# Optimization experiments

Measured on AMD Instinct MI355X. Metric: run time of the kernel, lower is better.

## Reference

```python
"""Hybrid bidirectional encoder trunk: DEPTH layers of parallel head-group token mixing
(differential attention | LongNet dilated sliding-window attention | 2-D neighbourhood attention)
followed by a gated conv-MLP, every sub-layer adaLN-modulated by a per-sequence vector c.

Inputs:  x (BATCH, SEQ, D_MODEL) float32, c (BATCH, D_MODEL) float32, plus per-layer parameters.
Output:  (BATCH, SEQ, D_MODEL) float32.
"""
import math
import jax, jax.numpy as jnp
from jax import lax
import numpy as np

D_MODEL = 1024
BATCH = 2
SEQ = 16384
DEPTH = 2

HEAD_DIM = 64
MIX_WIDTH = D_MODEL
N_HEADS_TOTAL = MIX_WIDTH // HEAD_DIM
N_HEADS_DIFF = N_HEADS_TOTAL // 4
N_HEADS_DIL = (N_HEADS_TOTAL - N_HEADS_DIFF) // 2
N_HEADS_NA = N_HEADS_TOTAL - N_HEADS_DIFF - N_HEADS_DIL
DIFF_QK_DIM = HEAD_DIM // 2
DIL_PATTERNS = ((128, 1), (512, 4), (2048, 16))
GRID_W = 64
NA_KH = 8
NA_KW = 16
D_FF = 2816
CONV_W = 3
ROPE_THETA = 10000.0
Q_BLOCK = 128
EPS = 1e-6
NEG = -1e30


def rms_norm(x, g):
    xf = x.astype(jnp.float32)
    y = xf * lax.rsqrt(jnp.mean(xf * xf, axis=-1, keepdims=True) + EPS)
    return y.astype(x.dtype) * g


def rope(x, pos):
    half = x.shape[-1] // 2
    inv = ROPE_THETA ** (-jnp.arange(half, dtype=jnp.float32) / half)
    ang = pos[..., None] * inv
    cos, sin = jnp.cos(ang), jnp.sin(ang)
    x1 = x[..., :half].astype(jnp.float32)
    x2 = x[..., half:].astype(jnp.float32)
    return jnp.concatenate([x1 * cos - x2 * sin, x2 * cos + x1 * sin], axis=-1).astype(x.dtype)


def diff_attention(q, k, v, diff_lambda, subln_g, layer_idx):
    B, H, S, _, DQK = q.shape
    DH = v.shape[-1]
    lam_init = 0.8 - 0.6 * math.exp(-0.3 * layer_idx)
    lq1, lk1, lq2, lk2 = diff_lambda[0], diff_lambda[1], diff_lambda[2], diff_lambda[3]
    lam = (jnp.exp(jnp.sum(lq1 * lk1).astype(jnp.float32))
           - jnp.exp(jnp.sum(lq2 * lk2).astype(jnp.float32)) + lam_init)
    scale = DQK ** -0.5
    n_blk = S // Q_BLOCK
    qb = q.reshape(B, H, n_blk, Q_BLOCK, 2, DQK).transpose(2, 0, 1, 3, 4, 5)

    def block(qi):
        s = jnp.einsum('bhqmd,bhkmd->bhmqk', qi, k).astype(jnp.float32) * scale
        p = jax.nn.softmax(s, axis=-1)
        a = p[:, :, 0] - lam * p[:, :, 1]
        return jnp.einsum('bhqk,bhkd->bhqd', a.astype(v.dtype), v)

    o = lax.map(block, qb)
    o = o.transpose(1, 2, 0, 3, 4).reshape(B, H, S, DH)
    return rms_norm(o, subln_g) * (1.0 - lam_init)


def banded_window_attention(q, k, v, r):
    lead = q.shape[:-2]
    L, DH = q.shape[-2:]
    n = -(-L // r)
    padl = [(0, 0)] * len(lead)
    qb = jnp.pad(q, padl + [(0, n * r - L), (0, 0)]).reshape(*lead, n, r, DH)

    def key_blocks(t):
        tp = jnp.pad(t, padl + [(r, (n + 1) * r - L), (0, 0)]).reshape(*lead, n + 2, r, DH)
        return jnp.concatenate([tp[..., :-2, :, :], tp[..., 1:-1, :, :], tp[..., 2:, :, :]], axis=-2)

    kb, vb = key_blocks(k), key_blocks(v)
    qi = jnp.arange(r)[:, None]
    kj = jnp.arange(3 * r)[None, :]
    key_pos = jnp.arange(n)[:, None, None] * r - r + kj
    mask = (kj >= qi) & (kj <= qi + 2 * r) & (key_pos >= 0) & (key_pos < L)
    s = jnp.einsum('...nqd,...nkd->...nqk', qb, kb).astype(jnp.float32) * (DH ** -0.5)
    s = jnp.where(mask, s, NEG)
    m = jnp.max(s, axis=-1, keepdims=True)
    p = jnp.exp(s - m)
    den = jnp.sum(p, axis=-1)
    o = jnp.einsum('...nqk,...nkd->...nqd', (p / den[..., None]).astype(v.dtype), vb)
    lse = m[..., 0] + jnp.log(den)
    return o.reshape(*lead, n * r, DH)[..., :L, :], lse.reshape(*lead, n * r)[..., :L]


def dilated_attention(q, k, v):
    B, H, S, DH = q.shape
    outs, lses = [], []
    for window, dil in DIL_PATTERNS:
        r = window // (2 * dil)
        L = S // dil

        def split(t):
            return t.reshape(B, H, L, dil, DH).transpose(0, 1, 3, 2, 4)

        o, lse = banded_window_attention(split(q), split(k), split(v), r)
        outs.append(o.transpose(0, 1, 3, 2, 4).reshape(B, H, S, DH))
        lses.append(lse.transpose(0, 1, 3, 2).reshape(B, H, S))
    w = jax.nn.softmax(jnp.stack(lses, axis=0), axis=0)
    out = jnp.sum(w[..., None] * jnp.stack(outs, axis=0).astype(jnp.float32), axis=0)
    return out.astype(q.dtype)


def neighborhood_attention(q, k, v, rpb):
    B, H, S, DH = q.shape
    rows = S // GRID_W
    kh = min(NA_KH, rows)
    kw = NA_KW
    qg = q.reshape(B, H, rows, GRID_W, DH)
    kg = k.reshape(B, H, rows, GRID_W, DH)
    vg = v.reshape(B, H, rows, GRID_W, DH)
    r = jnp.arange(rows)
    row_start = jnp.clip(r - kh // 2, 0, rows - kh)
    key_rows = row_start[:, None] + jnp.arange(kh)[None, :]
    kr = kg[:, :, key_rows]
    vr = vg[:, :, key_rows]
    col = jnp.arange(GRID_W)
    col_start = jnp.clip(col - kw // 2, 0, GRID_W - kw)
    col_mask = (col[None, :] >= col_start[:, None]) & (col[None, :] < col_start[:, None] + kw)
    dr = key_rows - r[:, None] + (NA_KH - 1)
    dc = jnp.clip(col[None, :] - col[:, None], -(kw - 1), kw - 1) + (NA_KW - 1)
    bias = rpb[:, dr[:, None, :, None], dc[None, :, None, :]]
    s = jnp.einsum('bhrqd,bhrjkd->bhrqjk', qg, kr).astype(jnp.float32) * (DH ** -0.5)
    s = s + bias[None].astype(jnp.float32)
    s = jnp.where(col_mask[:, None, :], s, NEG)
    p = jax.nn.softmax(s.reshape(B, H, rows, GRID_W, kh * GRID_W), axis=-1)
    o = jnp.einsum('bhrqn,bhrnd->bhrqd', p.astype(v.dtype), vr.reshape(B, H, rows, kh * GRID_W, DH))
    return o.reshape(B, H, S, DH)


def hybrid_mixer(h, w_in, diff_lambda, diff_subln, na_rpb, w_out, layer_idx):
    B, S, _ = h.shape
    proj = h @ w_in
    wa, wb, wc = N_HEADS_DIFF * HEAD_DIM, N_HEADS_DIL * HEAD_DIM, N_HEADS_NA * HEAD_DIM
    offs = np.cumsum([wa, wa, wa, wb, wb, wb, wc, wc, wc])[:-1].tolist()
    qa, ka, va, qb, kb, vb, qc, kc, vc = jnp.split(proj, offs, axis=-1)
    pos = jnp.arange(S, dtype=jnp.float32)

    def heads(t, n_h):
        return t.reshape(B, S, n_h, HEAD_DIM).transpose(0, 2, 1, 3)

    def diff_heads(t):
        return t.reshape(B, S, N_HEADS_DIFF, 2, DIFF_QK_DIM).transpose(0, 2, 1, 3, 4)

    def merge(o):
        return o.transpose(0, 2, 1, 3).reshape(B, S, -1)

    o_a = diff_attention(rope(diff_heads(qa), pos[:, None]), rope(diff_heads(ka), pos[:, None]),
                         heads(va, N_HEADS_DIFF), diff_lambda, diff_subln, layer_idx)
    o_b = dilated_attention(rope(heads(qb, N_HEADS_DIL), pos), rope(heads(kb, N_HEADS_DIL), pos),
                            heads(vb, N_HEADS_DIL))
    o_c = neighborhood_attention(heads(qc, N_HEADS_NA), heads(kc, N_HEADS_NA), heads(vc, N_HEADS_NA), na_rpb)
    o = jnp.concatenate([merge(o_a), merge(o_b), merge(o_c)], axis=-1)
    return o @ w_out


def conv_glu_ffn(h, w_up, conv_w, conv_b, w_down):
    S = h.shape[1]
    g, u = jnp.split(h @ w_up, 2, axis=-1)
    pad = CONV_W // 2
    gp = jnp.pad(g, ((0, 0), (pad, pad), (0, 0)))
    gc = conv_b
    for j in range(CONV_W):
        gc = gc + gp[:, j:j + S] * conv_w[j]
    return (jax.nn.silu(gc) * u) @ w_down


def setup_inputs(seed: int = 0) -> dict:
    key = jax.random.key(seed)
    ks = jax.random.split(key, 16)
    D = D_MODEL

    def nrm(k, shape, s):
        return jax.random.normal(k, shape, jnp.float32) * s

    return {
        "x": nrm(ks[0], (BATCH, SEQ, D), 1.0),
        "c": nrm(ks[1], (BATCH, D), 1.0),
        "w_ada": nrm(ks[2], (DEPTH, D, 6 * D), 0.5 * D ** -0.5),
        "b_ada": nrm(ks[3], (DEPTH, 6 * D), 0.02),
        "g_attn": 1.0 + nrm(ks[4], (DEPTH, D), 0.02),
        "w_in": nrm(ks[5], (DEPTH, D, 3 * MIX_WIDTH), D ** -0.5),
        "diff_lambda": nrm(ks[6], (DEPTH, 4, DIFF_QK_DIM), 0.1),
        "diff_subln": 1.0 + nrm(ks[7], (DEPTH, HEAD_DIM), 0.02),
        "na_rpb": nrm(ks[8], (DEPTH, N_HEADS_NA, 2 * NA_KH - 1, 2 * NA_KW - 1), 0.1),
        "w_out": nrm(ks[9], (DEPTH, MIX_WIDTH, D), MIX_WIDTH ** -0.5),
        "g_ffn": 1.0 + nrm(ks[10], (DEPTH, D), 0.02),
        "w_up": nrm(ks[11], (DEPTH, D, 2 * D_FF), D ** -0.5),
        "conv_w": nrm(ks[12], (DEPTH, CONV_W, D_FF), CONV_W ** -0.5),
        "conv_b": nrm(ks[13], (DEPTH, D_FF), 0.02),
        "w_down": nrm(ks[14], (DEPTH, D_FF, D), D_FF ** -0.5),
        "g_final": 1.0 + nrm(ks[15], (D,), 0.02),
    }


def reference(x, c, w_ada, b_ada, g_attn, w_in, diff_lambda, diff_subln, na_rpb, w_out,
              g_ffn, w_up, conv_w, conv_b, w_down, g_final):
    for l in range(DEPTH):
        mod = jax.nn.silu(c) @ w_ada[l] + b_ada[l]
        sh_a, sc_a, gt_a, sh_f, sc_f, gt_f = [m[:, None, :] for m in jnp.split(mod, 6, axis=-1)]
        h = rms_norm(x, g_attn[l]) * (1.0 + sc_a) + sh_a
        x = x + gt_a * hybrid_mixer(h, w_in[l], diff_lambda[l], diff_subln[l], na_rpb[l], w_out[l], l)
        h = rms_norm(x, g_ffn[l]) * (1.0 + sc_f) + sh_f
        x = x + gt_f * conv_glu_ffn(h, w_up[l], conv_w[l], conv_b[l], w_down[l])
    return rms_norm(x, g_final)
```

## Files before the change

kernel.hip:

```cpp
#include <hip/hip_runtime.h>
#include <hip/hip_cooperative_groups.h>
#include <cstdio>
#include <cstring>
#include <type_traits>
namespace cg = cooperative_groups;

#ifndef COOP
#define COOP 1
#endif

#define DI __device__ __forceinline__
#define LAS __attribute__((address_space(3)))
typedef unsigned short u16;
using bf16x8 = __attribute__((ext_vector_type(8))) short;
using s16x4  = __attribute__((ext_vector_type(4))) short;
using f32x16 = __attribute__((ext_vector_type(16))) float;
using f32x4  = __attribute__((ext_vector_type(4))) float;
typedef int v8i_t __attribute__((ext_vector_type(8)));
typedef __bf16 bf2_t __attribute__((ext_vector_type(2)));
typedef float f2_t __attribute__((ext_vector_type(2)));
#define MFMA32(a, b, c) __builtin_amdgcn_mfma_f32_32x32x16_bf16((a), (b), (c), 0, 0, 0)

constexpr int S = 16384, NTOK = 32768, DFF = 2816, NPROJ = 3072;
constexpr int NTHR = 512, NWAVE = 8;
// ... 94 lines not shown
      __builtin_amdgcn_fence(__ATOMIC_ACQUIRE, "agent");
      asm volatile("s_waitcnt vmcnt(0)" ::: "memory");
    }
  }
  __syncthreads();
}

DI int wmap_in(int np) {
  if (np >= 768 && np < 1536) { const int hb = np & ~63, w = np & 63, g = w >> 5, n = (w >> 4) & 1, i = w & 15; return hb + 16 * g + i + 32 * n; }
  return np;
}
DI int wmap_up(int np) {
  const int pn = np >> 8, w = np & 255, bj = w >> 7, q = w & 127;
  return bj ? (DFF + 128 * pn + q) : (128 * pn + q);
}

DI void phase_prep(KP p, float* smf) {
  const int tid = otid();
  if (blockIdx.x == 0 && tid < 64) p.kmax[tid] = 0u;
  constexpr int N_ADA = 192;
  constexpr int T_IN = 16 * 24, T_OUT = 16 * 8, T_UP = 16 * 44, T_DOWN = 44 * 8;
  constexpr int T_LAYER = T_IN + T_OUT + T_UP + T_DOWN;
  const int total = N_ADA + 2 * T_LAYER;
  for (int it = blockIdx.x; it < total; it += gridDim.x) {
    if (it < N_ADA) {
      const int l = it / 96, cgp = it % 96;
      float* sc = smf;
      float* red = smf + 2048;
      for (int i = tid; i < 2048; i += NTHR) { float v = p.c[i]; sc[i] = v / (1.f + __expf(-v)); }
      __syncthreads();
      const int kq = tid >> 6, cc = tid & 63, col = cgp * 64 + cc;
      const float* wp = p.w_ada + ((size_t)l * 1024 + kq * 128) * 6144 + col;
      float a0 = 0.f, a1 = 0.f;
#pragma unroll 8
      for (int k = 0; k < 128; ++k) { float w = wp[(size_t)k * 6144]; a0 += sc[kq * 128 + k] * w; a1 += sc[1024 + kq * 128 + k] * w; }
      red[(kq * 2 + 0) * 64 + cc] = a0; red[(kq * 2 + 1) * 64 + cc] = a1;
      __syncthreads();
      if (tid < 128) {
        const int b = tid >> 6, c2 = tid & 63;
        float s = 0.f;
#pragma unroll
        for (int q = 0; q < 8; ++q) s += red[(q * 2 + b) * 64 + c2];
        p.mod[(l * 2 + b) * 6144 + cgp * 64 + c2] = s + p.b_ada[l * 6144 + cgp * 64 + c2];
      }
    } else {
      int idx = it - N_ADA; const int l = idx / T_LAYER; int j = idx % T_LAYER;
      const float* W; u16* dst; int Kd, N, tk, tn, kind;
      if (j < T_IN) { W = p.w_in + (size_t)l * 1024 * 3072; dst = p.wt_in + (size_t)l * 3072 * 1024; Kd = 1024; N = 3072; tk = j / 24; tn = j % 24; kind = 0; }
      else if (j < T_IN + T_OUT) { j -= T_IN; W = p.w_out + (size_t)l * 1024 * 1024; dst = p.wt_out + (size_t)l * 1024 * 1024; Kd = 1024; N = 1024; tk = j / 8; tn = j % 8; kind = 1; }
      else if (j < T_IN + T_OUT + T_UP) { j -= T_IN + T_OUT; W = p.w_up + (size_t)l * 1024 * 5632; dst = p.wt_up + (size_t)l * 5632 * 1024; Kd = 1024; N = 5632; tk = j / 44; tn = j % 44; kind = 2; }
      else { j -= T_IN + T_OUT + T_UP; W = p.w_down + (size_t)l * 2816 * 1024; dst = p.wt_down + (size_t)l * 1024 * 2816; Kd = 2816; N = 1024; tk = j / 8; tn = j % 8; kind = 3; }
      const int hb = tid >> 8, t = tid & 255;
      const int k0 = tk * 64, n0 = (tn * 2 + hb) * 64;
      float* tile = smf + hb * (64 * 65);
      const int nn = t & 63;
      const int np = n0 + nn;
      const int srccol = (kind == 0) ? wmap_in(np) : (kind == 2) ? wmap_up(np) : np;
#pragma unroll 4
      for (int i = 0; i < 16; ++i) { const int kk = i * 4 + (t >> 6); tile[kk * 65 + nn] = W[(size_t)(k0 + kk) * N + srccol]; }
      __syncthreads();
      const int nrow = t >> 2, kc = (t & 3) * 16;
      unsigned pk[8];
#pragma unroll
      for (int q = 0; q < 8; ++q) pk[q] = pack2(tile[(kc + 2 * q) * 65 + nrow], tile[(kc + 2 * q + 1) * 65 + nrow]);
      uint4* dp = (uint4*)(dst + (size_t)(n0 + nrow) * Kd + k0 + kc);
      dp[0] = make_uint4(pk[0], pk[1], pk[2], pk[3]);
      dp[1] = make_uint4(pk[4], pk[5], pk[6], pk[7]);
    }
    __syncthreads();
  }
}

DI float wave_sum(float v) {
#pragma unroll
  for (int o = 32; o >= 1; o >>= 1) v += __shfl_xor(v, o);
  return v;
}

template <int MODE>
DI void phase_norm(const float* xin, const float* g, const float* modl, int sh_off, int sc_off, u16* hout, float* fout) {
  const int tid = otid(); const int lane = tid & 63, w = tid >> 6;
  for (int row = blockIdx.x * NWAVE + w; row < NTOK; row += gridDim.x * NWAVE) {
    const int b = row >> 14;
    const float4* xr = (const float4*)(xin + (size_t)row * 1024);
    float4 v[4];
#pragma unroll
    for (int i = 0; i < 4; ++i) v[i] = xr[lane + i * 64];
    float ss = 0.f;
#pragma unroll
    for (int i = 0; i < 4; ++i) ss += v[i].x * v[i].x + v[i].y * v[i].y + v[i].z * v[i].z + v[i].w * v[i].w;
    ss = wave_sum(ss);
    const float inv = rsqrtf(ss * (1.f / 1024.f) + 1e-6f);
// ... 152 lines not shown
      const int gcol0 = u.pn * 256 + bj * 128 + wc * 32;
      int mode; float scale = 1.f;
      if (gcol0 < 256) { mode = 1; scale = QSCALE_DIFF; }
      else if (gcol0 < 512) { mode = 1; }
      else if (gcol0 < 768) { mode = 0; }
      else if (gcol0 < 1152) { mode = 2; scale = QSCALE_64; }
      else if (gcol0 < 1536) { mode = 2; }
      else if (gcol0 < 1920) { mode = 0; }
      else if (gcol0 < 2304) { mode = 0; scale = QSCALE_64; }
      else { mode = 0; }
      f32x4 invv;
#pragma unroll
      for (int e = 0; e < 4; ++e) invv[e] = (mode == 1) ? i16[e] : i32v[e];
      int c1, c2;
      if (mode == 2) { const int hb = gcol0 & ~63, g = wc & 1; c1 = hb + 16 * g + 4 * fq; c2 = c1 + 32; }
      else { c1 = gcol0 + 4 * fq; c2 = c1 + 16; }
#pragma unroll
      for (int ai = 0; ai < 2; ++ai)
#pragma unroll
        for (int m = 0; m < 4; ++m) {
          const int row = u.pm * 256 + ai * 128 + wr * 64 + m * 16 + fr;
          f32x4 x1 = acc[ai][bj][m][0], x2 = acc[ai][bj][m][1];
          if (mode != 0) {
            const float pos = (float)(row & (S - 1));
#pragma unroll
            for (int e = 0; e < 4; ++e) {
              const float ang = __fmul_rn(pos, invv[e]);
              float sn, cs; sincos_big(ang, sn, cs);
              const float y1 = x1[e] * cs - x2[e] * sn, y2 = x2[e] * cs + x1[e] * sn;
              x1[e] = y1; x2[e] = y2;
            }
          }
          u16* dp = proj + (size_t)row * NPROJ;
          *(uint2*)(dp + c1) = make_uint2(pack2(x1[0] * scale, x1[1] * scale), pack2(x1[2] * scale, x1[3] * scale));
          *(uint2*)(dp + c2) = make_uint2(pack2(x2[0] * scale, x2[1] * scale), pack2(x2[2] * scale, x2[3] * scale));
          if (gcol0 >= 512 && gcol0 < 768) {
            const int hd = (gcol0 - 512) >> 6, d0 = (gcol0 & 63) + 4 * fq;
            unsigned char* vp = vt8 + ((size_t)((row >> 14) * 4 + hd) * 64 + d0) * S + (row & (S - 1));
            const int w1a = __builtin_amdgcn_cvt_pk_fp8_f32(x1[0], x1[1], 0, false), w1b = __builtin_amdgcn_cvt_pk_fp8_f32(x1[2], x1[3], 0, false);
            const int w2a = __builtin_amdgcn_cvt_pk_fp8_f32(x2[0], x2[1], 0, false), w2b = __builtin_amdgcn_cvt_pk_fp8_f32(x2[2], x2[3], 0, false);
            vp[0] = (unsigned char)(w1a & 0xff); vp[(size_t)S] = (unsigned char)((w1a >> 8) & 0xff); vp[(size_t)2 * S] = (unsigned char)(w1b & 0xff); vp[(size_t)3 * S] = (unsigned char)((w1b >> 8) & 0xff);
            unsigned char* vq = vp + (size_t)16 * S;
            vq[0] = (unsigned char)(w2a & 0xff); vq[(size_t)S] = (unsigned char)((w2a >> 8) & 0xff); vq[(size_t)2 * S] = (unsigned char)(w2b & 0xff); vq[(size_t)3 * S] = (unsigned char)((w2b >> 8) & 0xff);
          }
        }
    }
  }
};

struct EpiResid {
  const float* xold; float* xnew; const float* gate;
  DI void operator()(const f32x4 (&acc)[2][2][4][2], const pg8::Unit& u, int wr, int wc, int fr, int fq) const {
    const int b = (u.pm * 256) >> 14;
    const int col0 = u.pn * 256 + wc * 32 + 4 * fq;
    f32x4 gv[2][2];
#pragma unroll
    for (int bj = 0; bj < 2; ++bj)
#pragma unroll
      for (int n = 0; n < 2; ++n) gv[bj][n] = *(const f32x4*)(gate + b * 6144 + col0 + bj * 128 + n * 16);
#pragma unroll
    for (int ai = 0; ai < 2; ++ai)
#pragma unroll
      for (int m = 0; m < 4; ++m) {
        const size_t off = (size_t)(u.pm * 256 + ai * 128 + wr * 64 + m * 16 + fr) * 1024 + col0;
        f32x4 xo[2][2];
#pragma unroll
        for (int bj = 0; bj < 2; ++bj)
#pragma unroll
// ... 106 lines not shown
#pragma unroll
    for (int mb = 0; mb < 2; ++mb)
#pragma unroll
      for (int i = 0; i < 16; ++i) O[mb][i] *= alpha;
  }
#pragma unroll
  for (int sp = 0; sp < 2; ++sp) {
    unsigned q4[4];
#pragma unroll
    for (int q = 0; q < 4; ++q) {
      const float p0 = exp2_hw(sv[8 * sp + 2 * q] - m_run), p1 = exp2_hw(sv[8 * sp + 2 * q + 1] - m_run);
      l_run += p0; l_run += p1;
      q4[q] = pack2(p0, p1);
    }
    pk[sp] = __builtin_bit_cast(bf16x8, make_uint4(q4[0], q4[1], q4[2], q4[3]));
  }
}
DI void local_store_out(const f32x16 (&O)[2], float l_run, u16* op, int hh) {
  const float l = l_run + __shfl_xor(l_run, 32);
  const float il = 1.f / l;
#pragma unroll
  for (int mb = 0; mb < 2; ++mb)
#pragma unroll
    for (int g = 0; g < 4; ++g) {
      const int d = mb * 32 + 8 * g + 4 * hh;
      *(uint2*)(op + d) = make_uint2(pack2(O[mb][4 * g] * il, O[mb][4 * g + 1] * il), pack2(O[mb][4 * g + 2] * il, O[mb][4 * g + 3] * il));
    }
}

constexpr int KS_STRIDE = 72;
constexpr int KS_BUF = 64 * KS_STRIDE, VS_BUF = 64 * VROW;
DI void swin_attn_item(KP p, int item, u16* sm) {
  const int tid = otid(), lane = tid & 63, w = __builtin_amdgcn_readfirstlane(tid >> 6), r = lane & 31, hh = lane >> 5;
  u16* Ks = sm; u16* Vs = sm + 2 * KS_BUF;
  const int bhp = item >> 6, sub = item & 63;
  const int pat = bhp % 3, bh = bhp / 3, head = bh % 6, b = bh / 6;
  const int sh = 2 * pat, L = S >> sh;
  const int cls = sub >> (6 - sh), pb = sub & ((64 >> sh) - 1);
  const int P = pb * 256;
  const int qp = P + 32 * w + r, tq = cls + (qp << sh);
  const u16* prow = p.proj + (size_t)b * S * NPROJ;
  bf16x8 qf[4];
#pragma unroll
  for (int s = 0; s < 4; ++s) qf[s] = *(const bf16x8*)(prow + (size_t)tq * NPROJ + 768 + head * 64 + s * 16 + 8 * hh);
  f32x16 O[2];
#pragma unroll
  for (int mb = 0; mb < 2; ++mb)
#pragma unroll
    for (int i = 0; i < 16; ++i) O[mb][i] = 0.f;
  float m_run = -1e20f, l_run = 0.f;
  const int key0 = tid >> 3, ch = tid & 7;
  const u16* kg = prow + 1152 + head * 64 + ch * 8;
  auto gk = [&](int j) __attribute__((always_inline)) -> const u16* {
    int kp = P - 64 + 64 * j + key0; kp = kp < 0 ? 0 : (kp > L - 1 ? L - 1 : kp);
    return kg + (size_t)(cls + (kp << sh)) * NPROJ;
  };
  const uint4 k0 = *(const uint4*)gk(0), v0 = *(const uint4*)(gk(0) + 384), k1 = *(const uint4*)gk(1), v1 = *(const uint4*)(gk(1) + 384);
  const uint4 k2 = *(const uint4*)gk(2), v2 = *(const uint4*)(gk(2) + 384), k3 = *(const uint4*)gk(3), v3 = *(const uint4*)(gk(3) + 384);
  const uint4 k4 = *(const uint4*)gk(4), v4 = *(const uint4*)(gk(4) + 384), k5 = *(const uint4*)gk(5), v5 = *(const uint4*)(gk(5) + 384);
  auto lstore = [&](int buf, const uint4& kr, const uint4& vr) __attribute__((always_inline)) {
    *(uint4*)(Ks + buf * KS_BUF + key0 * KS_STRIDE + ch * 8) = kr;
    *(uint4*)(Vs + buf * VS_BUF + key0 * VROW + ch * 8) = vr;
  };
  lstore(0, k0, v0);
  __syncthreads();
  const int jlo = w >> 1;
#pragma unroll
  for (int j = 0; j < 6; ++j) {
    const int buf = j & 1;
    const bool half_only = (w & 1) ? (j == jlo) : (j == jlo + 2);
    if (j >= jlo && j <= jlo + 2 && !half_only) {
      f32x16 Sc[2];
#pragma unroll
      for (int i = 0; i < 16; ++i) { Sc[0][i] = 0.f; Sc[1][i] = 0.f; }
#pragma unroll
      for (int s = 0; s < 4; ++s)
#pragma unroll
        for (int h2 = 0; h2 < 2; ++h2) {
          const bf16x8 kf = *(const bf16x8*)(Ks + buf * KS_BUF + (h2 * 32 + r) * KS_STRIDE + s * 16 + 8 * hh);
          Sc[h2] = MFMA32(kf, qf[s], Sc[h2]);
        }
      const int dbase = (64 * j - 32 * w) + 4 * hh - r;
      const int kbase = P - 64 + 64 * j + 4 * hh;
      float sv[2][16];
#pragma unroll
      for (int h2 = 0; h2 < 2; ++h2)
#pragma unroll
        for (int i = 0; i < 16; ++i) {
          const int c = h2 * 32 + (i & 3) + 8 * (i >> 2);
          const bool valid = ((unsigned)(dbase + c) <= 128u) && ((unsigned)(kbase + c) < (unsigned)L);
          sv[h2][i] = valid ? Sc[h2][i] : NEGBIG;
        }
      bf16x8 pk[2][2];
      local_softmax_step(sv, m_run, l_run, O, pk);
#pragma unroll
      for (int h2 = 0; h2 < 2; ++h2)
#pragma unroll
        for (int sp = 0; sp < 2; ++sp)
#pragma unroll
          for (int mb = 0; mb < 2; ++mb) {
            const bf16x8 vf = v_frag_tr(Vs + buf * VS_BUF, h2 * 32, mb, sp, lane);
            O[mb] = MFMA32(vf, pk[h2][sp], O[mb]);
          }
    } else if (j >= jlo && j <= jlo + 2) {
      const int hs = (w & 1) * 32;
      f32x16 Sc;
#pragma unroll
      for (int i = 0; i < 16; ++i) Sc[i] = 0.f;
#pragma unroll
      for (int s = 0; s < 4; ++s) {
        const bf16x8 kf = *(const bf16x8*)(Ks + buf * KS_BUF + (hs + r) * KS_STRIDE + s * 16 + 8 * hh);
        Sc = MFMA32(kf, qf[s], Sc);
      }
      const int dbase = (64 * j - 32 * w) + hs + 4 * hh - r;
      const int kbase = P - 64 + 64 * j + hs + 4 * hh;
      float sv[16];
#pragma unroll
      for (int i = 0; i < 16; ++i) {
        const int c = (i & 3) + 8 * (i >> 2);
        const bool valid = ((unsigned)(dbase + c) <= 128u) && ((unsigned)(kbase + c) < (unsigned)L);
        sv[i] = valid ? Sc[i] : NEGBIG;
      }
      bf16x8 pk[2];
      local_softmax_step1(sv, m_run, l_run, O, pk);
#pragma unroll
      for (int sp = 0; sp < 2; ++sp)
#pragma unroll
        for (int mb = 0; mb < 2; ++mb) {
          const bf16x8 vf = v_frag_tr(Vs + buf * VS_BUF, hs, mb, sp, lane);
          O[mb] = MFMA32(vf, pk[sp], O[mb]);
        }
    }
    if (j == 0) lstore(1, k1, v1);
    if (j == 1) lstore(0, k2, v2);
    if (j == 2) lstore(1, k3, v3);
    if (j == 3) lstore(0, k4, v4);
    if (j == 4) lstore(1, k5, v5);
    __syncthreads();
  }
  const size_t orow = (size_t)pat * NTOK + (size_t)b * S + tq;
  const float l = l_run + __shfl_xor(l_run, 32);
  if (hh == 0) p.lse[orow * 6 + head] = m_run + __log2f(l);
  local_store_out(O, l_run, p.odil + orow * 384 + head * 64, hh);
}

DI void combine_dil(KP p) {
  const int tid = otid();
  for (int tc = blockIdx.x; tc < 256; tc += gridDim.x) {
#pragma unroll 1
    for (int idx = tid; idx < 128 * 48; idx += NTHR) {
      const int tok = tc * 128 + idx / 48, c8 = idx % 48, head = c8 >> 3;
      float ls[3], wgt[3];
#pragma unroll
      for (int q = 0; q < 3; ++q) ls[q] = p.lse[((size_t)q * NTOK + tok) * 6 + head];
      const float mx = fmaxf(ls[0], fmaxf(ls[1], ls[2]));
      float sum = 0.f;
#pragma unroll
      for (int q = 0; q < 3; ++q) { wgt[q] = exp2_hw(ls[q] - mx); sum += wgt[q]; }
      const float isum = 1.f / sum;
      float acc[8];
#pragma unroll
      for (int e = 0; e < 8; ++e) acc[e] = 0.f;
#pragma unroll
      for (int q = 0; q < 3; ++q) {
        const uint4 v = *(const uint4*)(p.odil + ((size_t)q * NTOK + tok) * 384 + c8 * 8);
        const float wq = wgt[q] * isum;
        acc[0] += wq * bflo(v.x); acc[1] += wq * bfhi(v.x); acc[2] += wq * bflo(v.y); acc[3] += wq * bfhi(v.y);
        acc[4] += wq * bflo(v.z); acc[5] += wq * bfhi(v.z); acc[6] += wq * bflo(v.w); acc[7] += wq * bfhi(v.w);
      }
      *(uint4*)(p.o + (size_t)tok * 1024 + 256 + c8 * 8) = make_uint4(pack2(acc[0], acc[1]), pack2(acc[2], acc[3]), pack2(acc[4], acc[5]), pack2(acc[6], acc[7]));
    }
  }
}

constexpr int RPB_PAD = 48, RPB_LDS = 15 * 31 + 2 * RPB_PAD;
DI void na_attn_item(KP p, int layer, int item, u16* sm) {
  const int tid = otid(), lane = tid & 63, w = __builtin_amdgcn_readfirstlane(tid >> 6), r = lane & 31, hh = lane >> 5;
  u16* Ks = sm; u16* Vs = sm + 2 * KS_BUF;
  const int b = item / (6 * 64), rem = item % (6 * 64), head = rem / 64, g = rem % 64;
  auto rstart = [](int x) { int v = x - 4; return v < 0 ? 0 : (v > 248 ? 248 : v); };
  const int qra = 4 * g + 2 * (w >> 2), cgp = w & 3;
  const int qr = qra + (r >> 4), qc = 16 * cgp + (r & 15), tq = qr * 64 + qc;
  int kc0 = 16 * cgp - 8; kc0 = kc0 < 0 ? 0 : (kc0 > 32 ? 32 : kc0);
  const int wlo = rstart(qra), whi = rstart(qra + 1) + 8;
  const int rs_q = rstart(qr);
  const int rs_lo = rstart(4 * g), rs_hi = rstart(4 * g + 3) + 7;
  const u16* prow = p.proj + (size_t)b * S * NPROJ;
  const float* rpb = p.na_rpb + ((size_t)layer * 6 + head) * 15 * 31;
  bf16x8 qf[4];
#pragma unroll
  for (int s = 0; s < 4; ++s) qf[s] = *(const bf16x8*)(prow + (size_t)tq * NPROJ + 1920 + head * 64 + s * 16 + 8 * hh);
  int cs = qc - 8; cs = cs < 0 ? 0 : (cs > 48 ? 48 : cs);
  float* rtab = (float*)(sm + 2 * KS_BUF + 2 * VS_BUF);
  for (int i = tid; i < RPB_LDS; i += NTHR) { const int j = i - RPB_PAD; rtab[i] = (j >= 0 && j < 15 * 31) ? rpb[j] * LOG2E : 0.f; }
  const int vbase = kc0 + 4 * hh - cs;
  f32x16 O[2];
#pragma unroll
  for (int mb = 0; mb < 2; ++mb)
#pragma unroll
    for (int i = 0; i < 16; ++i) O[mb][i] = 0.f;
  float m_run = -1e20f, l_run = 0.f;
  uint4 kr, vr, kr2, vr2, kr3, vr3;
  const int key0 = tid >> 3, ch = tid & 7;
  const u16* kg = prow + (size_t)key0 * NPROJ + 2304 + head * 64 + ch * 8;
  auto gload = [&](int krow, uint4& kd, uint4& vd) __attribute__((always_inline)) {
    const u16* src = kg + (size_t)((krow > 255 ? 255 : krow) * 64) * NPROJ;
    kd = *(const uint4*)src; vd = *(const uint4*)(src + 384);
  };
  auto lstore = [&](int buf) __attribute__((always_inline)) {
    *(uint4*)(Ks + buf * KS_BUF + key0 * KS_STRIDE + ch * 8) = kr;
    *(uint4*)(Vs + buf * VS_BUF + key0 * VROW + ch * 8) = vr;
  };
  gload(rs_lo, kr, vr); lstore(0);
  gload(rs_lo + 1, kr, vr); gload(rs_lo + 2, kr2, vr2);
  __syncthreads();
  for (int krow = rs_lo; krow <= rs_hi; ++krow) {
    const int buf = (krow - rs_lo) & 1;
    gload(krow + 3, kr3, vr3);
    if (krow >= wlo && krow < whi) {
      f32x16 Sc;
#pragma unroll
      for (int i = 0; i < 16; ++i) Sc[i] = 0.f;
#pragma unroll
      for (int s = 0; s < 4; ++s) {
        const bf16x8 kf = *(const bf16x8*)(Ks + buf * KS_BUF + (kc0 + r) * KS_STRIDE + s * 16 + 8 * hh);
        Sc = MFMA32(kf, qf[s], Sc);
      }
      const float* rowp = rtab + RPB_PAD + (krow - qr + 7) * 31 + 15 + kc0 + 4 * hh - qc;
      const bool rowok = (unsigned)(krow - rs_q) < 8u;
      float sv[16];
#pragma unroll
      for (int i = 0; i < 16; ++i) {
        const int c = (i & 3) + 8 * (i >> 2);
        const bool valid = rowok && ((unsigned)(vbase + c) < 16u);
        sv[i] = valid ? (Sc[i] + rowp[c]) : NEGBIG;
      }
      bf16x8 pk[2];
      local_softmax_step1(sv, m_run, l_run, O, pk);
#pragma unroll
      for (int sp = 0; sp < 2; ++sp)
#pragma unroll
        for (int mb = 0; mb < 2; ++mb) {
          const bf16x8 vf = v_frag_tr(Vs + buf * VS_BUF, kc0, mb, sp, lane);
          O[mb] = MFMA32(vf, pk[sp], O[mb]);
        }
    }
    lstore(buf ^ 1);
    kr = kr2; vr = vr2; kr2 = kr3; vr2 = vr3;
    __syncthreads();
  }
  local_store_out(O, l_run, p.o + (size_t)(b * S + tq) * 1024 + 640 + head * 64, hh);
}

DI void kmax_item(KP p, int layer, int kidx) {
  const int tid = otid(); const int gid = kidx * NTHR + tid;
  const int row = gid >> 2, head = gid & 3, b = row >> 14;
  const uint4* kp = (const uint4*)(p.proj + (size_t)row * NPROJ + 256 + head * 64);
  float n0 = 0.f, n1 = 0.f;
#pragma unroll
  for (int c = 0; c < 8; ++c) {
    const uint4 v = kp[c];
    const unsigned e[4] = {v.x, v.y, v.z, v.w};
    float s = 0.f;
#pragma unroll
    for (int q = 0; q < 4; ++q) { const float a = bflo(e[q]), bq = bfhi(e[q]); s += a * a + bq * bq; }
    if (c >= 4) n1 += s; else n0 += s;
  }
#pragma unroll
  for (int o = 4; o <= 32; o <<= 1) { n0 = fmaxf(n0, __shfl_xor(n0, o)); n1 = fmaxf(n1, __shfl_xor(n1, o)); }
  if ((tid & 63) < 4) {
    unsigned* km = p.kmax + layer * 16 + (b * 4 + head) * 2;
    atomicMax(km, __float_as_uint(n0)); atomicMax(km + 1, __float_as_uint(n1));
  }
}

DI void phase_local(KP p, int layer, u16* sm) {
  constexpr int N_DIL = 2304, N_NA = 768, N_KM = 256;
  for (int it = blockIdx.x; it < N_DIL + N_NA + N_KM; it += gridDim.x) {
    __syncthreads();
    if (it < N_DIL) swin_attn_item(p, it, sm);
    else if (it < N_DIL + N_NA) na_attn_item(p, layer, it - N_DIL, sm);
    else kmax_item(p, layer, it - N_DIL - N_NA);
  }
}

constexpr int VL_STRIDE = 80;
constexpr int VL_BUF = 64 * VL_STRIDE;
DI void phase_diff(KP p, int layer, u16* sm) {
  combine_dil(p);
  const int tid = otid(), lane = tid & 63, w = __builtin_amdgcn_readfirstlane(tid >> 6), r = lane & 31, hh = lane >> 5;
  u16* Ks = sm; unsigned char* Vl = (unsigned char*)(sm + 2 * KS_BUF);
  float lam;
  {
    const float* dl = p.diff_lambda + layer * 128;
    float a = 0.f, c2 = 0.f;
    if (lane < 32) { a = dl[lane] * dl[32 + lane]; c2 = dl[64 + lane] * dl[96 + lane]; }
    a = wave_sum(a); c2 = wave_sum(c2);
    lam = __expf(a) - __expf(c2) + p.lam_init[layer];
  }
  const float lam_init = p.lam_init[layer];
  const float* sg = p.diff_subln + layer * 64;
  for (int it = blockIdx.x; it < 512; it += gridDim.x) {
    const int bh = it >> 6, qb = it & 63, b = bh >> 2, head = bh & 3;
    const u16* prow = p.proj + (size_t)b * S * NPROJ;
    const int tq = qb * 256 + w * 32 + r;
    bf16x8 qf[2][2];
    float qn[2];
#pragma unroll
    for (int m = 0; m < 2; ++m) {
      qn[m] = 0.f;
#pragma unroll
      for (int s = 0; s < 2; ++s) {
        qf[m][s] = *(const bf16x8*)(prow + (size_t)tq * NPROJ + head * 64 + m * 32 + s * 16 + 8 * hh);
#pragma unroll
        for (int j = 0; j < 8; ++j) { const float v = bf2f((u16)qf[m][s][j]); qn[m] += v * v; }
      }
      qn[m] += __shfl_xor(qn[m], 32);
    }
    float mbnd[2];
#pragma unroll
    for (int m = 0; m < 2; ++m) {
      const float km = __uint_as_float(p.kmax[layer * 16 + bh * 2 + m]);
      mbnd[m] = fmaxf(sqrtf(qn[m] * km) - 15.f, 0.f);
    }
    const bool noshift = __builtin_amdgcn_ballot_w64(mbnd[0] == 0.f && mbnd[1] == 0.f) == ~0ull;
    f32x16 O[2][2];
#pragma unroll
    for (int m = 0; m < 2; ++m)
#pragma unroll
      for (int mb = 0; mb < 2; ++mb)
#pragma unroll
        for (int i = 0; i < 16; ++i) O[m][mb][i] = 0.f;
    f32x16 L[2];
#pragma unroll
    for (int m = 0; m < 2; ++m)
#pragma unroll
      for (int i = 0; i < 16; ++i) L[m][i] = 0.f;
    v8i_t ones8;
#pragma unroll
    for (int v = 0; v < 8; ++v) ones8[v] = 0x38383838;
    uint4 kr, kr2, kr3; uint2 vr, vr2, vr3;
    const int key0 = tid >> 3, ch = tid & 7;
    const u16* kg = prow + (size_t)key0 * NPROJ + 256 + head * 64 + ch * 8;
    const unsigned char* vg = p.vt8 + ((size_t)bh * 64 + key0) * S + ch * 8;
    auto gload = [&](int kt, uint4& kd, uint2& vd) __attribute__((always_inline)) {
      kd = *(const uint4*)(kg + (size_t)((kt & 255) * 64) * NPROJ);
      vd = *(const uint2*)(vg + (kt & 255) * 64);
    };
    auto lstore = [&](int buf) __attribute__((always_inline)) {
      *(uint4*)(Ks + buf * KS_BUF + key0 * KS_STRIDE + ch * 8) = kr;
      unsigned char* vd = Vl + buf * VL_BUF + key0 * VL_STRIDE + 4 * ch;
      *(unsigned*)vd = vr.x; *(unsigned*)(vd + 32) = vr.y;
    };
    gload(0, kr, vr); lstore(0);
    gload(1, kr, vr); gload(2, kr2, vr2);
    __syncthreads();
    if (w >= 4) __builtin_amdgcn_s_setprio(1);
    auto tile_loop = [&](auto shifted) __attribute__((always_inline)) {
      constexpr bool SH = decltype(shifted)::value;
      for (int kt = 0; kt < 256; ++kt) {
        const int buf = kt & 1;
        gload(kt + 3, kr3, vr3);
        f32x16 Sc[2][2];
#pragma unroll
        for (int sub = 0; sub < 2; ++sub)
#pragma unroll
          for (int m = 0; m < 2; ++m) {
#pragma unroll
            for (int i = 0; i < 16; ++i) Sc[sub][m][i] = 0.f;
#pragma unroll
            for (int s = 0; s < 2; ++s) {
              const bf16x8 kf = *(const bf16x8*)(Ks + buf * KS_BUF + (sub * 32 + r) * KS_STRIDE + m * 32 + s * 16 + 8 * hh);
              Sc[sub][m] = MFMA32(kf, qf[m][s], Sc[sub][m]);
            }
          }
        v8i_t pf[2];
#pragma unroll
        for (int sub = 0; sub < 2; ++sub)
#pragma unroll
          for (int m = 0; m < 2; ++m)
#pragma unroll
            for (int g = 0; g < 4; ++g) {
              float pv[4];
#pragma unroll
              for (int e = 0; e < 4; ++e) pv[e] = exp2_hw(SH ? (Sc[sub][m][4 * g + e] - mbnd[m]) : Sc[sub][m][4 * g + e]);
              int wd = __builtin_amdgcn_cvt_pk_bf8_f32(pv[0], pv[1], 0, false);
              wd = __builtin_amdgcn_cvt_pk_bf8_f32(pv[2], pv[3], wd, true);
              pf[m][4 * sub + g] = wd;
            }
#pragma unroll
        for (int mb = 0; mb < 2; ++mb) {
          const v8i_t vf = *(const v8i_t*)(Vl + buf * VL_BUF + (mb * 32 + r) * VL_STRIDE + 32 * hh);
          O[0][mb] = __builtin_amdgcn_mfma_scale_f32_32x32x64_f8f6f4(vf, pf[0], O[0][mb], 0, 1, 0, 0x7F7F7F7F, 0, 0x7F7F7F7F);
          O[1][mb] = __builtin_amdgcn_mfma_scale_f32_32x32x64_f8f6f4(vf, pf[1], O[1][mb], 0, 1, 0, 0x7F7F7F7F, 0, 0x7F7F7F7F);
        }
        L[0] = __builtin_amdgcn_mfma_scale_f32_32x32x64_f8f6f4(ones8, pf[0], L[0], 0, 1, 0, 0x7F7F7F7F, 0, 0x7F7F7F7F);
        L[1] = __builtin_amdgcn_mfma_scale_f32_32x32x64_f8f6f4(ones8, pf[1], L[1], 0, 1, 0, 0x7F7F7F7F, 0, 0x7F7F7F7F);
        lstore(buf ^ 1);
        kr = kr2; vr = vr2; kr2 = kr3; vr2 = vr3;
        __syncthreads();
      }
    };
    if (noshift) tile_loop(std::false_type{}); else tile_loop(std::true_type{});
    __builtin_amdgcn_s_setprio(0);
    const float l0 = L[0][0], l1 = L[1][0];
    const float i0 = 1.f / l0, i1 = lam / l1;
    float ss = 0.f;
#pragma unroll
    for (int mb = 0; mb < 2; ++mb)
#pragma unroll
      for (int i = 0; i < 16; ++i) { const float v = O[0][mb][i] * i0 - O[1][mb][i] * i1; O[0][mb][i] = v; ss += v * v; }
    ss += __shfl_xor(ss, 32);
    const float inv = rsqrtf(ss * (1.f / 64.f) + 1e-6f) * (1.f - lam_init);
    u16* op = p.o + (size_t)(b * S + tq) * 1024 + head * 64;
#pragma unroll
    for (int mb = 0; mb < 2; ++mb)
#pragma unroll
      for (int g = 0; g < 4; ++g) {
        const int d = mb * 32 + 8 * g + 4 * hh;
        const float4 g4 = *(const float4*)(sg + d);
        *(uint2*)(op + d) = make_uint2(pack2(O[0][mb][4 * g] * inv * g4.x, O[0][mb][4 * g + 1] * inv * g4.y),
                                       pack2(O[0][mb][4 * g + 2] * inv * g4.z, O[0][mb][4 * g + 3] * inv * g4.w));
      }
  }
}

DI void phase_proj(KP p, int layer, LAS unsigned char* lds) {
  pg8::StaticOrder so; so.init(128, 12, gridDim.x, blockIdx.x);
  EpiProj e; e.proj = p.proj; e.vt8 = p.vt8;
  pg8::gemm_phase<pg8::AMapPlain>(lds, p.h, p.wt_in + (size_t)layer * 3072 * 1024, 1024, so, e);
}
DI void phase_resid(const u16* A, int K, const u16* Bt, const float* xold, float* xnew, const float* gate, LAS unsigned char* lds) {
// ... 113 lines not shown
```

Before: 4.662 ms.

## Deepen LDS buffering in attention loops, skip redundant V stores, reorder item mapping

Several changes land together. The dilated and neighbourhood attention loops move to four LDS buffers, so they synchronise every two tiles instead of every tile. The diff-attention loop now processes two key tiles per barrier, and its P is converted to an 8-bit format by packing f16 high bytes instead of calling the bf8 convert. The projection epilogue no longer writes the bf16 V columns that are only consumed as fp8. The attention items are interleaved across blocks, the prep loops are unrolled further, and weight loads are batched. Together these aim to cut barrier and latency stalls, at the cost of more LDS per block (which may lower occupancy) and a slight change in the P rounding mode.

```diff
diff --git a/kernel.hip b/kernel.hip
--- a/kernel.hip
+++ b/kernel.hip
@@ -150,7 +150,7 @@
       const int kq = tid >> 6, cc = tid & 63, col = cgp * 64 + cc;
       const float* wp = p.w_ada + ((size_t)l * 1024 + kq * 128) * 6144 + col;
       float a0 = 0.f, a1 = 0.f;
-#pragma unroll 8
+#pragma unroll 32
       for (int k = 0; k < 128; ++k) { float w = wp[(size_t)k * 6144]; a0 += sc[kq * 128 + k] * w; a1 += sc[1024 + kq * 128 + k] * w; }
       red[(kq * 2 + 0) * 64 + cc] = a0; red[(kq * 2 + 1) * 64 + cc] = a1;
       __syncthreads();
@@ -174,8 +174,11 @@
       const int nn = t & 63;
       const int np = n0 + nn;
       const int srccol = (kind == 0) ? wmap_in(np) : (kind == 2) ? wmap_up(np) : np;
-#pragma unroll 4
-      for (int i = 0; i < 16; ++i) { const int kk = i * 4 + (t >> 6); tile[kk * 65 + nn] = W[(size_t)(k0 + kk) * N + srccol]; }
+      float wv[16];
+#pragma unroll
+      for (int i = 0; i < 16; ++i) wv[i] = W[(size_t)(k0 + i * 4 + (t >> 6)) * N + srccol];
+#pragma unroll
+      for (int i = 0; i < 16; ++i) tile[(i * 4 + (t >> 6)) * 65 + nn] = wv[i];
       __syncthreads();
       const int nrow = t >> 2, kc = (t & 3) * 16;
       unsigned pk[8];
@@ -394,8 +397,10 @@
             }
           }
           u16* dp = proj + (size_t)row * NPROJ;
-          *(uint2*)(dp + c1) = make_uint2(pack2(x1[0] * scale, x1[1] * scale), pack2(x1[2] * scale, x1[3] * scale));
-          *(uint2*)(dp + c2) = make_uint2(pack2(x2[0] * scale, x2[1] * scale), pack2(x2[2] * scale, x2[3] * scale));
+          if (!(gcol0 >= 512 && gcol0 < 768)) {
+            *(uint2*)(dp + c1) = make_uint2(pack2(x1[0] * scale, x1[1] * scale), pack2(x1[2] * scale, x1[3] * scale));
+            *(uint2*)(dp + c2) = make_uint2(pack2(x2[0] * scale, x2[1] * scale), pack2(x2[2] * scale, x2[3] * scale));
+          }
           if (gcol0 >= 512 && gcol0 < 768) {
             const int hd = (gcol0 - 512) >> 6, d0 = (gcol0 & 63) + 4 * fq;
             unsigned char* vp = vt8 + ((size_t)((row >> 14) * 4 + hd) * 64 + d0) * S + (row & (S - 1));
@@ -568,7 +573,7 @@
 constexpr int KS_BUF = 64 * KS_STRIDE, VS_BUF = 64 * VROW;
 DI void swin_attn_item(KP p, int item, u16* sm) {
   const int tid = otid(), lane = tid & 63, w = __builtin_amdgcn_readfirstlane(tid >> 6), r = lane & 31, hh = lane >> 5;
-  u16* Ks = sm; u16* Vs = sm + 2 * KS_BUF;
+  u16* Ks = sm; u16* Vs = sm + 4 * KS_BUF;
   const int bhp = item >> 6, sub = item & 63;
   const int pat = bhp % 3, bh = bhp / 3, head = bh % 6, b = bh / 6;
   const int sh = 2 * pat, L = S >> sh;
@@ -598,12 +603,12 @@
     *(uint4*)(Ks + buf * KS_BUF + key0 * KS_STRIDE + ch * 8) = kr;
     *(uint4*)(Vs + buf * VS_BUF + key0 * VROW + ch * 8) = vr;
   };
-  lstore(0, k0, v0);
+  lstore(0, k0, v0); lstore(1, k1, v1);
   __syncthreads();
   const int jlo = w >> 1;
 #pragma unroll
   for (int j = 0; j < 6; ++j) {
-    const int buf = j & 1;
+    const int buf = j & 3;
     const bool half_only = (w & 1) ? (j == jlo) : (j == jlo + 2);
     if (j >= jlo && j <= jlo + 2 && !half_only) {
       f32x16 Sc[2];
@@ -667,12 +672,8 @@
           O[mb] = MFMA32(vf, pk[sp], O[mb]);
         }
     }
-    if (j == 0) lstore(1, k1, v1);
-    if (j == 1) lstore(0, k2, v2);
-    if (j == 2) lstore(1, k3, v3);
-    if (j == 3) lstore(0, k4, v4);
-    if (j == 4) lstore(1, k5, v5);
-    __syncthreads();
+    if (j == 1) { lstore(2, k2, v2); lstore(3, k3, v3); __syncthreads(); }
+    if (j == 3) { lstore(0, k4, v4); lstore(1, k5, v5); __syncthreads(); }
   }
   const size_t orow = (size_t)pat * NTOK + (size_t)b * S + tq;
   const float l = l_run + __shfl_xor(l_run, 32);
@@ -712,7 +713,7 @@
 constexpr int RPB_PAD = 48, RPB_LDS = 15 * 31 + 2 * RPB_PAD;
 DI void na_attn_item(KP p, int layer, int item, u16* sm) {
   const int tid = otid(), lane = tid & 63, w = __builtin_amdgcn_readfirstlane(tid >> 6), r = lane & 31, hh = lane >> 5;
-  u16* Ks = sm; u16* Vs = sm + 2 * KS_BUF;
+  u16* Ks = sm; u16* Vs = sm + 4 * KS_BUF;
   const int b = item / (6 * 64), rem = item % (6 * 64), head = rem / 64, g = rem % 64;
   auto rstart = [](int x) { int v = x - 4; return v < 0 ? 0 : (v > 248 ? 248 : v); };
   const int qra = 4 * g + 2 * (w >> 2), cgp = w & 3;
@@ -727,7 +728,7 @@
 #pragma unroll
   for (int s = 0; s < 4; ++s) qf[s] = *(const bf16x8*)(prow + (size_t)tq * NPROJ + 1920 + head * 64 + s * 16 + 8 * hh);
   int cs = qc - 8; cs = cs < 0 ? 0 : (cs > 48 ? 48 : cs);
-  float* rtab = (float*)(sm + 2 * KS_BUF + 2 * VS_BUF);
+  float* rtab = (float*)(sm + 4 * KS_BUF + 4 * VS_BUF);
   for (int i = tid; i < RPB_LDS; i += NTHR) { const int j = i - RPB_PAD; rtab[i] = (j >= 0 && j < 15 * 31) ? rpb[j] * LOG2E : 0.f; }
   const int vbase = kc0 + 4 * hh - cs;
   f32x16 O[2];
@@ -736,7 +737,7 @@
 #pragma unroll
     for (int i = 0; i < 16; ++i) O[mb][i] = 0.f;
   float m_run = -1e20f, l_run = 0.f;
-  uint4 kr, vr, kr2, vr2, kr3, vr3;
+  uint4 kr, vr, kr2, vr2;
   const int key0 = tid >> 3, ch = tid & 7;
   const u16* kg = prow + (size_t)key0 * NPROJ + 2304 + head * 64 + ch * 8;
   auto gload = [&](int krow, uint4& kd, uint4& vd) __attribute__((always_inline)) {
@@ -748,11 +749,11 @@
     *(uint4*)(Vs + buf * VS_BUF + key0 * VROW + ch * 8) = vr;
   };
   gload(rs_lo, kr, vr); lstore(0);
-  gload(rs_lo + 1, kr, vr); gload(rs_lo + 2, kr2, vr2);
+  gload(rs_lo + 1, kr, vr); lstore(1);
+  gload(rs_lo + 2, kr, vr); gload(rs_lo + 3, kr2, vr2);
   __syncthreads();
   for (int krow = rs_lo; krow <= rs_hi; ++krow) {
-    const int buf = (krow - rs_lo) & 1;
-    gload(krow + 3, kr3, vr3);
+    const int buf = (krow - rs_lo) & 3;
     if (krow >= wlo && krow < whi) {
       f32x16 Sc;
 #pragma unroll
@@ -781,9 +782,12 @@
           O[mb] = MFMA32(vf, pk[sp], O[mb]);
         }
     }
-    lstore(buf ^ 1);
-    kr = kr2; vr = vr2; kr2 = kr3; vr2 = vr3;
-    __syncthreads();
+    if (buf & 1) {
+      lstore((buf + 1) & 3);
+      { const uint4 tk = kr, tv = vr; kr = kr2; vr = vr2; lstore((buf + 2) & 3); kr = tk; vr = tv; }
+      gload(krow + 3, kr, vr); gload(krow + 4, kr2, vr2);
+      __syncthreads();
+    }
   }
   local_store_out(O, l_run, p.o + (size_t)(b * S + tq) * 1024 + 640 + head * 64, hh);
 }
@@ -814,8 +818,8 @@
   constexpr int N_DIL = 2304, N_NA = 768, N_KM = 256;
   for (int it = blockIdx.x; it < N_DIL + N_NA + N_KM; it += gridDim.x) {
     __syncthreads();
-    if (it < N_DIL) swin_attn_item(p, it, sm);
-    else if (it < N_DIL + N_NA) na_attn_item(p, layer, it - N_DIL, sm);
+    if (it < N_DIL) swin_attn_item(p, (it & 7) * (N_DIL / 8) + (it >> 3), sm);
+    else if (it < N_DIL + N_NA) { const int j = it - N_DIL; na_attn_item(p, layer, (j & 7) * (N_NA / 8) + (j >> 3), sm); }
     else kmax_item(p, layer, it - N_DIL - N_NA);
   }
 }
@@ -825,7 +829,7 @@
 DI void phase_diff(KP p, int layer, u16* sm) {
   combine_dil(p);
   const int tid = otid(), lane = tid & 63, w = __builtin_amdgcn_readfirstlane(tid >> 6), r = lane & 31, hh = lane >> 5;
-  u16* Ks = sm; unsigned char* Vl = (unsigned char*)(sm + 2 * KS_BUF);
+  u16* Ks = sm; unsigned char* Vl = (unsigned char*)(sm + 4 * KS_BUF);
   float lam;
   {
     const float* dl = p.diff_lambda + layer * 128;
@@ -875,65 +879,71 @@
     v8i_t ones8;
 #pragma unroll
     for (int v = 0; v < 8; ++v) ones8[v] = 0x38383838;
-    uint4 kr, kr2, kr3; uint2 vr, vr2, vr3;
+    uint4 kra, krb; uint2 vra, vrb;
     const int key0 = tid >> 3, ch = tid & 7;
     const u16* kg = prow + (size_t)key0 * NPROJ + 256 + head * 64 + ch * 8;
     const unsigned char* vg = p.vt8 + ((size_t)bh * 64 + key0) * S + ch * 8;
-    auto gload = [&](int kt, uint4& kd, uint2& vd) __attribute__((always_inline)) {
-      kd = *(const uint4*)(kg + (size_t)((kt & 255) * 64) * NPROJ);
-      vd = *(const uint2*)(vg + (kt & 255) * 64);
+    auto gload = [&](int st) __attribute__((always_inline)) {
+      const int t0 = (st & 127) * 2;
+      kra = *(const uint4*)(kg + (size_t)(t0 * 64) * NPROJ); krb = *(const uint4*)(kg + (size_t)(t0 * 64 + 64) * NPROJ);
+      vra = *(const uint2*)(vg + t0 * 64); vrb = *(const uint2*)(vg + t0 * 64 + 64);
     };
     auto lstore = [&](int buf) __attribute__((always_inline)) {
-      *(uint4*)(Ks + buf * KS_BUF + key0 * KS_STRIDE + ch * 8) = kr;
-      unsigned char* vd = Vl + buf * VL_BUF + key0 * VL_STRIDE + 4 * ch;
-      *(unsigned*)vd = vr.x; *(unsigned*)(vd + 32) = vr.y;
+      u16* kd = Ks + buf * (2 * KS_BUF) + key0 * KS_STRIDE + ch * 8;
+      *(uint4*)kd = kra; *(uint4*)(kd + KS_BUF) = krb;
+      unsigned char* vd = Vl + buf * (2 * VL_BUF) + key0 * VL_STRIDE + 4 * ch;
+      *(unsigned*)vd = vra.x; *(unsigned*)(vd + 32) = vra.y;
+      *(unsigned*)(vd + VL_BUF) = vrb.x; *(unsigned*)(vd + VL_BUF + 32) = vrb.y;
     };
-    gload(0, kr, vr); lstore(0);
-    gload(1, kr, vr); gload(2, kr2, vr2);
+    gload(0); lstore(0);
     __syncthreads();
     if (w >= 4) __builtin_amdgcn_s_setprio(1);
     auto tile_loop = [&](auto shifted) __attribute__((always_inline)) {
       constexpr bool SH = decltype(shifted)::value;
-      for (int kt = 0; kt < 256; ++kt) {
-        const int buf = kt & 1;
-        gload(kt + 3, kr3, vr3);
-        f32x16 Sc[2][2];
-#pragma unroll
-        for (int sub = 0; sub < 2; ++sub)
-#pragma unroll
-          for (int m = 0; m < 2; ++m) {
-#pragma unroll
-            for (int i = 0; i < 16; ++i) Sc[sub][m][i] = 0.f;
-#pragma unroll
-            for (int s = 0; s < 2; ++s) {
-              const bf16x8 kf = *(const bf16x8*)(Ks + buf * KS_BUF + (sub * 32 + r) * KS_STRIDE + m * 32 + s * 16 + 8 * hh);
-              Sc[sub][m] = MFMA32(kf, qf[m][s], Sc[sub][m]);
+      for (int st = 0; st < 128; ++st) {
+        const int buf = st & 1;
+        gload(st + 1);
+#pragma unroll
+        for (int hf = 0; hf < 2; ++hf) {
+          const u16* Kt = Ks + buf * (2 * KS_BUF) + hf * KS_BUF;
+          const unsigned char* Vt = Vl + buf * (2 * VL_BUF) + hf * VL_BUF;
+          f32x16 Sc[2][2];
+#pragma unroll
+          for (int sub = 0; sub < 2; ++sub)
+#pragma unroll
+            for (int m = 0; m < 2; ++m) {
+#pragma unroll
+              for (int i = 0; i < 16; ++i) Sc[sub][m][i] = 0.f;
+#pragma unroll
+              for (int s = 0; s < 2; ++s) {
+                const bf16x8 kf = *(const bf16x8*)(Kt + (sub * 32 + r) * KS_STRIDE + m * 32 + s * 16 + 8 * hh);
+                Sc[sub][m] = MFMA32(kf, qf[m][s], Sc[sub][m]);
+              }
             }
+          v8i_t pf[2];
+#pragma unroll
+          for (int sub = 0; sub < 2; ++sub)
+#pragma unroll
+            for (int m = 0; m < 2; ++m)
+#pragma unroll
+              for (int g = 0; g < 4; ++g) {
+                float pv[4];
+#pragma unroll
+                for (int e = 0; e < 4; ++e) pv[e] = exp2_hw(SH ? (Sc[sub][m][4 * g + e] - mbnd[m]) : Sc[sub][m][4 * g + e]);
+                const unsigned ha = __builtin_bit_cast(unsigned, __builtin_amdgcn_cvt_pkrtz(pv[0], pv[1]));
+                const unsigned hb = __builtin_bit_cast(unsigned, __builtin_amdgcn_cvt_pkrtz(pv[2], pv[3]));
+                pf[m][4 * sub + g] = (int)__builtin_amdgcn_perm(hb, ha, 0x07050301u);
+              }
+#pragma unroll
+          for (int mb = 0; mb < 2; ++mb) {
+            const v8i_t vf = *(const v8i_t*)(Vt + (mb * 32 + r) * VL_STRIDE + 32 * hh);
+            O[0][mb] = __builtin_amdgcn_mfma_scale_f32_32x32x64_f8f6f4(vf, pf[0], O[0][mb], 0, 1, 0, 0x7F7F7F7F, 0, 0x7F7F7F7F);
+            O[1][mb] = __builtin_amdgcn_mfma_scale_f32_32x32x64_f8f6f4(vf, pf[1], O[1][mb], 0, 1, 0, 0x7F7F7F7F, 0, 0x7F7F7F7F);
           }
-        v8i_t pf[2];
-#pragma unroll
-        for (int sub = 0; sub < 2; ++sub)
-#pragma unroll
-          for (int m = 0; m < 2; ++m)
-#pragma unroll
-            for (int g = 0; g < 4; ++g) {
-              float pv[4];
-#pragma unroll
-              for (int e = 0; e < 4; ++e) pv[e] = exp2_hw(SH ? (Sc[sub][m][4 * g + e] - mbnd[m]) : Sc[sub][m][4 * g + e]);
-              int wd = __builtin_amdgcn_cvt_pk_bf8_f32(pv[0], pv[1], 0, false);
-              wd = __builtin_amdgcn_cvt_pk_bf8_f32(pv[2], pv[3], wd, true);
-              pf[m][4 * sub + g] = wd;
-            }
-#pragma unroll
-        for (int mb = 0; mb < 2; ++mb) {
-          const v8i_t vf = *(const v8i_t*)(Vl + buf * VL_BUF + (mb * 32 + r) * VL_STRIDE + 32 * hh);
-          O[0][mb] = __builtin_amdgcn_mfma_scale_f32_32x32x64_f8f6f4(vf, pf[0], O[0][mb], 0, 1, 0, 0x7F7F7F7F, 0, 0x7F7F7F7F);
-          O[1][mb] = __builtin_amdgcn_mfma_scale_f32_32x32x64_f8f6f4(vf, pf[1], O[1][mb], 0, 1, 0, 0x7F7F7F7F, 0, 0x7F7F7F7F);
+          L[0] = __builtin_amdgcn_mfma_scale_f32_32x32x64_f8f6f4(ones8, pf[0], L[0], 0, 1, 0, 0x7F7F7F7F, 0, 0x7F7F7F7F);
+          L[1] = __builtin_amdgcn_mfma_scale_f32_32x32x64_f8f6f4(ones8, pf[1], L[1], 0, 1, 0, 0x7F7F7F7F, 0, 0x7F7F7F7F);
         }
-        L[0] = __builtin_amdgcn_mfma_scale_f32_32x32x64_f8f6f4(ones8, pf[0], L[0], 0, 1, 0, 0x7F7F7F7F, 0, 0x7F7F7F7F);
-        L[1] = __builtin_amdgcn_mfma_scale_f32_32x32x64_f8f6f4(ones8, pf[1], L[1], 0, 1, 0, 0x7F7F7F7F, 0, 0x7F7F7F7F);
         lstore(buf ^ 1);
-        kr = kr2; vr = vr2; kr2 = kr3; vr2 = vr3;
         __syncthreads();
       }
     };
```

Measured after the change: 4.487 ms. 3.8% less time.
